# Optimization experiments

Hardware: AMD Instinct MI355X
Metric: run time of the kernel (lower is better)

The kernel has to match this reference:

```python
"""Hybrid YOCO-style decoder trunk: causal multi-scale pooling layers, then dilated sliding-window attention layers over one shared K/V.

Inputs:
  x (BATCH, SEQ, D_MODEL) float32 residual stream; c (BATCH, D_MODEL) float32 per-sequence conditioning vector.
  Learned parameters are listed in setup_inputs().
Output:
  (BATCH, SEQ, D_MODEL) float32, the final-RMSNormed residual stream after DEPTH layers.

Layers 0..DEPTH//2-1 use the multi-scale pooling mixer. After the last of them (including its channel mixer) one
K/V set for all dilation branches is projected from the residual stream. Every later layer attends to that K/V with
its own query and output projections. Every layer ends with a gated FFN that has a causal depthwise convolution.
Every sub-layer uses RMSNorm pre-normalisation with adaLN shift/scale from c and an adaLN gate on the residual add.
"""
import math
import jax, jax.numpy as jnp
from jax import lax
import numpy as np

D_MODEL = 1024
BATCH = 8
SEQ = 4096
DEPTH = 4

N_POOL_LAYERS = DEPTH // 2
N_ATTN_LAYERS = DEPTH - N_POOL_LAYERS
POOL_WINDOWS = (2, 4, 8, 16)
N_POOL_GROUPS = len(POOL_WINDOWS)
POOL_GROUP_DIM = D_MODEL // N_POOL_GROUPS
BRANCHES = ((128, 1), (512, 4), (2048, 16))
N_BRANCHES = len(BRANCHES)
HEAD_DIM = 64
N_HEADS = D_MODEL // HEAD_DIM
D_ATTN = N_HEADS * HEAD_DIM
ATTN_BLOCK = 128
D_FF = 2816
CONV_WIDTH = 3
EPS = 1e-6
ADA_SCALE = 0.5


def _rmsnorm(x, g):
    x32 = x.astype(jnp.float32)
    y = x32 * lax.rsqrt(jnp.mean(x32 * x32, axis=-1, keepdims=True) + EPS)
    return (y * g.astype(jnp.float32)).astype(x.dtype)


def _modulate(h, shift, scale):
    return h * (1 + scale[:, None, :]) + shift[:, None, :]


def _alibi_slopes(n):
    """Standard ALiBi geometric slopes for n heads, sorted from steepest to shallowest."""
    def pow2(m):
        start = 2.0 ** (-(2.0 ** -(math.log2(m) - 3)))
        return [start ** (i + 1) for i in range(m)]
    if math.log2(n).is_integer():
        s = pow2(n)
    else:
        c = 2 ** math.floor(math.log2(n))
        s = pow2(c) + pow2(2 * c)[0::2][: n - c]
    s = np.asarray(s, dtype=np.float32)
    return -np.sort(-s)


def _pool_mixer(h, w_in, w_grp, scale, w_out):
    """Causal multi-scale pooling: per channel group, trailing mean over w positions minus the token itself."""
    b, s, _ = h.shape
    u = (h @ w_in).reshape(b, s, N_POOL_GROUPS, POOL_GROUP_DIM)
    u32 = u.astype(jnp.float32)
    csum = jnp.cumsum(u32, axis=1)
    t = jnp.arange(s)
    outs = []
    for g, w in enumerate(POOL_WINDOWS):
        cs = csum[:, :, g]
        lag = jnp.pad(cs, ((0, 0), (w, 0), (0, 0)))[:, :s]
        count = jnp.minimum(t + 1, w).astype(jnp.float32)[None, :, None]
        pooled = (cs - lag) / count - u32[:, :, g]
        outs.append(jnp.einsum('bsc,cd->bsd', pooled.astype(h.dtype), w_grp[g]))
    y = jnp.concatenate(outs, axis=-1) * scale
    return y @ w_out


def _causal_dwconv(a, w, bias):
    """Causal depthwise convolution over positions. a: (B, S, F); w: (CONV_WIDTH, F); bias: (F,)."""
    s = a.shape[1]
    ap = jnp.pad(a, ((0, 0), (CONV_WIDTH - 1, 0), (0, 0)))
    y = bias
    for k in range(CONV_WIDTH):
        y = y + ap[:, k:k + s] * w[k]
    return y


def _conv_ffn(h, w_up, conv_w, conv_b, w_down):
    a, v = jnp.split(h @ w_up, 2, axis=-1)
    a = _causal_dwconv(a, conv_w, conv_b)
    return (jax.nn.silu(a) * v) @ w_down


def _dilated_branch(q, k, v, window, dilation, slopes):
    """One dilation branch with causal ALiBi attention.

    Each query at position t attends to keys t, t-d, t-2d, ... , t-window.
    Keys are gathered by stride, splitting positions into d residue classes, and each strided
    subsequence gets a banded causal window of window//d steps, evaluated in blocks of ATTN_BLOCK
    queries against the previous and current key blocks.
    q, k, v: (B, S, H, hd); slopes: (H,). Returns out (B, S, H, hd) and log-denominator (B, S, H).
    """
    b, s, h, dh = q.shape
    n_steps = window // dilation
    blk = max(ATTN_BLOCK, n_steps)
    sub_len = s // dilation
    nb = -(-sub_len // blk)
    sub_pad = nb * blk

    def to_sub(t):
        t = t.reshape(b, sub_len, dilation, h, dh).transpose(0, 2, 1, 3, 4).reshape(b * dilation, sub_len, h, dh)
        return jnp.pad(t, ((0, 0), (0, sub_pad - sub_len), (0, 0), (0, 0)))

    def with_prev(t):
        tb = t.reshape(-1, nb, blk, h, dh)
        prev = jnp.pad(tb, ((0, 0), (1, 0), (0, 0), (0, 0), (0, 0)))[:, :nb]
        return jnp.concatenate([prev, tb], axis=2)

    qb = to_sub(q).reshape(-1, nb, blk, h, dh)
    kb = with_prev(to_sub(k))
    vb = with_prev(to_sub(v))

    scores = jnp.einsum('bnqhd,bnkhd->bnhqk', qb, kb).astype(jnp.float32) * (dh ** -0.5)
    qi = jnp.arange(blk)[:, None] + blk
    ki = jnp.arange(2 * blk)[None, :]
    delta = qi - ki
    key_idx = jnp.arange(nb)[:, None] * blk + jnp.arange(2 * blk)[None, :] - blk
    valid = ((delta >= 0) & (delta <= n_steps))[None] & (key_idx >= 0)[:, None, :]
    bias = -slopes[:, None, None] * (delta * dilation).astype(jnp.float32)[None]
    scores = jnp.where(valid[None, :, None], scores + bias[None, None], -jnp.inf)
    lse = jax.nn.logsumexp(scores, axis=-1)
    p = jnp.exp(scores - lse[..., None])
    out = jnp.einsum('bnhqk,bnkhd->bnqhd', p.astype(v.dtype), vb)

    out = out.reshape(b, dilation, sub_pad, h, dh)[:, :, :sub_len]
    out = out.transpose(0, 2, 1, 3, 4).reshape(b, s, h, dh)
    lse = lse.transpose(0, 1, 3, 2).reshape(b, dilation, sub_pad, h)[:, :, :sub_len]
    lse = lse.transpose(0, 2, 1, 3).reshape(b, s, h)
    return out, lse


def _dilated_attention(h, kv, w_q, w_o, slopes):
    """Mixture of dilations: per head slot, branch outputs weighted by their softmax denominators.

    h: (B, S, D); kv: (B, S, 2, N_BRANCHES, H, hd) shared; slopes: (N_BRANCHES, H).
    """
    b, s, _ = h.shape
    q = (h @ w_q).reshape(b, s, N_BRANCHES, N_HEADS, HEAD_DIM)
    outs, lses = [], []
    for g, (window, dil) in enumerate(BRANCHES):
        o, l = _dilated_branch(q[:, :, g], kv[:, :, 0, g], kv[:, :, 1, g], window, dil, slopes[g])
        outs.append(o)
        lses.append(l)
    wts = jax.nn.softmax(jnp.stack(lses, axis=0), axis=0)
    o = jnp.sum(wts[..., None] * jnp.stack(outs, axis=0).astype(jnp.float32), axis=0)
    return o.reshape(b, s, D_ATTN).astype(h.dtype) @ w_o


def setup_inputs(seed: int = 0) -> dict:
    key = jax.random.key(seed)
    ks = jax.random.split(key, 24)

    def nrm(k, shape, scale):
        return jax.random.normal(k, shape, jnp.float32) * scale

    D, F, G = D_MODEL, D_FF, N_BRANCHES
    return {
        "x": nrm(ks[0], (BATCH, SEQ, D), 1.0),
        "c": nrm(ks[1], (BATCH, D), 1.0),
        "ada_w": nrm(ks[2], (DEPTH, D, 6 * D), ADA_SCALE * D ** -0.5),
        "ada_b": nrm(ks[3], (DEPTH, 6 * D), 0.02),
        "norm1_g": 1.0 + nrm(ks[4], (DEPTH, D), 0.05),
        "norm2_g": 1.0 + nrm(ks[5], (DEPTH, D), 0.05),
        "pool_w_in": nrm(ks[6], (N_POOL_LAYERS, D, D), D ** -0.5),
        "pool_w_grp": nrm(ks[7], (N_POOL_LAYERS, N_POOL_GROUPS, POOL_GROUP_DIM, POOL_GROUP_DIM), POOL_GROUP_DIM ** -0.5),
        "pool_scale": 1.0 + nrm(ks[8], (N_POOL_LAYERS, D), 0.1),
        "pool_w_out": nrm(ks[9], (N_POOL_LAYERS, D, D), D ** -0.5),
        "kv_norm_g": 1.0 + nrm(ks[10], (D,), 0.05),
        "kv_ada_w": nrm(ks[11], (D, 2 * D), ADA_SCALE * D ** -0.5),
        "kv_ada_b": nrm(ks[12], (2 * D,), 0.02),
        "w_kv": nrm(ks[13], (D, 2 * G * D_ATTN), D ** -0.5),
        "attn_w_q": nrm(ks[14], (N_ATTN_LAYERS, D, G * D_ATTN), D ** -0.5),
        "attn_w_o": nrm(ks[15], (N_ATTN_LAYERS, D_ATTN, D), D_ATTN ** -0.5),
        "ffn_w_up": nrm(ks[16], (DEPTH, D, 2 * F), D ** -0.5),
        "ffn_conv_w": nrm(ks[17], (DEPTH, CONV_WIDTH, F), CONV_WIDTH ** -0.5),
        "ffn_conv_b": nrm(ks[18], (DEPTH, F), 0.02),
        "ffn_w_down": nrm(ks[19], (DEPTH, F, D), F ** -0.5),
        "final_g": 1.0 + nrm(ks[20], (D,), 0.05),
    }


def reference(x, c, ada_w, ada_b, norm1_g, norm2_g, pool_w_in, pool_w_grp, pool_scale, pool_w_out,
              kv_norm_g, kv_ada_w, kv_ada_b, w_kv, attn_w_q, attn_w_o,
              ffn_w_up, ffn_conv_w, ffn_conv_b, ffn_w_down, final_g):
    b, s, _ = x.shape
    cond = jax.nn.silu(c)
    slopes = jnp.asarray(_alibi_slopes(N_BRANCHES * N_HEADS)).reshape(N_BRANCHES, N_HEADS)
    kv = None
    for layer in range(DEPTH):
        mod = cond @ ada_w[layer] + ada_b[layer]
        sh1, sc1, g1, sh2, sc2, g2 = jnp.split(mod, 6, axis=-1)
        h = _modulate(_rmsnorm(x, norm1_g[layer]), sh1, sc1)
        if layer < N_POOL_LAYERS:
            y = _pool_mixer(h, pool_w_in[layer], pool_w_grp[layer], pool_scale[layer], pool_w_out[layer])
        else:
            if layer == N_POOL_LAYERS:
                kv_shift, kv_scale = jnp.split(cond @ kv_ada_w + kv_ada_b, 2, axis=-1)
                hkv = _modulate(_rmsnorm(x, kv_norm_g), kv_shift, kv_scale)
                kv = (hkv @ w_kv).reshape(b, s, 2, N_BRANCHES, N_HEADS, HEAD_DIM)
            j = layer - N_POOL_LAYERS
            y = _dilated_attention(h, kv, attn_w_q[j], attn_w_o[j], slopes)
        x = x + g1[:, None, :] * y
        h = _modulate(_rmsnorm(x, norm2_g[layer]), sh2, sc2)
        x = x + g2[:, None, :] * _conv_ffn(h, ffn_w_up[layer], ffn_conv_w[layer], ffn_conv_b[layer], ffn_w_down[layer])
    return _rmsnorm(x, final_g)
```

## Files before the change

kernel.hip:

```cpp
#include <hip/hip_runtime.h>
#include <hip/hip_cooperative_groups.h>
#include <cstdio>
#include <cstdint>
#include <cmath>
namespace cg = cooperative_groups;

#define LAS __attribute__((address_space(3)))
typedef unsigned short bf16_t;
typedef short bf16x8 __attribute__((ext_vector_type(8)));
typedef short s16x4 __attribute__((ext_vector_type(4)));
typedef float f32x4 __attribute__((ext_vector_type(4)));
typedef float f32x16 __attribute__((ext_vector_type(16)));
typedef unsigned u32x4 __attribute__((ext_vector_type(4)));
typedef unsigned u32x2 __attribute__((ext_vector_type(2)));

constexpr int SEQ = 4096, DM = 1024, NB = 8, MTOT = NB * SEQ, FF = 2816, NUP = 2 * FF, DEPTH = 4;
constexpr int MC = 16384;
constexpr float EPS = 1e-6f;
constexpr float LOG2E = 1.4426950408889634f;
constexpr int NTHREADS = 512, NWAVES = 8;
constexpr int LDS_BYTES = 147456;

constexpr size_t MiB = 1u << 20;
constexpr size_t WS_MOD = 0;
// ... 252 lines not shown
            PG8_WAIT_V(8); PG8_WAIT_L(0); PG8_BAR; PG8_MMA(0, 0, At, B0); PG8_MMA(0, 1, At, B1); PG8_BAR; PG8_SCHED;
            PG8_LDA(At, 1, 1); PG8_STAGE(PG8_SB(1, 0), b3, voffB); PG8_STAGE(PG8_SB(1, 1), b3 + hstepB, voffB); PG8_STAGE(PG8_SA(1, 0), a3, voffA);
            PG8_WAIT_V(8); PG8_WAIT_L(0); PG8_BAR; PG8_MMA(1, 0, At, B0); PG8_MMA(1, 1, At, B1); PG8_BAR; PG8_SCHED;
        }
        if (wr == 0) PG8_BAR;
        E(acc, cur, wr, wc, fr, fq);
        if (!has_next) break;
#pragma unroll
        for (int a = 0; a < 2; ++a)
#pragma unroll
            for (int b = 0; b < 2; ++b)
#pragma unroll
                for (int m = 0; m < 4; ++m)
#pragma unroll
                    for (int n = 0; n < 2; ++n) acc[a][b][m][n] = (f32x4){0.f, 0.f, 0.f, 0.f};
        cur = nxt; cA = nA; cB = nB; ++ui;
        if (wr == 1) PG8_BAR;
    }
    PG8_WAIT_V(0);
    PG8_BAR;
#undef PG8_SA
#undef PG8_SB
#undef PG8_STAGE
#undef PG8_LDA
#undef PG8_LDB
#undef PG8_MMA
#undef PG8_WAIT_V
#undef PG8_WAIT_L
#undef PG8_BAR
#undef PG8_SCHED
#undef PG8_BASEA
#undef PG8_BASEB
}
}

struct Ctx { LAS unsigned char* lds; int tid, lane, wave, bid, G; };
__device__ __forceinline__ Ctx relaunder(const Ctx& F0) { Ctx F = F0; int t = threadIdx.x; asm volatile("" : "+v"(t)); F.tid = t; F.lane = t & 63; F.wave = __builtin_amdgcn_readfirstlane(t >> 6); return F; }

template <bool AVPERM>
__device__ __forceinline__ void transpose_item(const float* W, int K, int N, bf16_t* WT, int row_off, LAS float* scr, int item, int lane) {
    const int nblk = N / 32, kb = item / nblk, nb = item % nblk, k0 = 64 * kb, n0 = 32 * nb;
    const int d0 = AVPERM ? (n0 < FF ? (n0 >> 7) * 256 + (n0 & 127) : ((n0 - FF) >> 7) * 256 + 128 + ((n0 - FF) & 127)) : n0;
    float wv[32];
#pragma unroll
    for (int i = 0; i < 32; ++i) { const int kk = 2 * i + (lane >> 5); wv[i] = W[(size_t)(k0 + kk) * N + n0 + (lane & 31)]; }
#pragma unroll
    for (int i = 0; i < 32; ++i) { const int kk = 2 * i + (lane >> 5); scr[kk * 33 + (lane & 31)] = wv[i]; }
    LDS_WAIT(); asm volatile("" ::: "memory");
    const int c = lane & 7;
#pragma unroll
    for (int j = 0; j < 4; ++j) { const int n = (lane >> 3) + 8 * j; const LAS float* s = scr + (8 * c) * 33 + n;
        u32x4 o; o.x = pk2(s[0 * 33], s[1 * 33]); o.y = pk2(s[2 * 33], s[3 * 33]); o.z = pk2(s[4 * 33], s[5 * 33]); o.w = pk2(s[6 * 33], s[7 * 33]);
        *(u32x4*)(WT + (size_t)(row_off + d0 + n) * K + k0 + 8 * c) = o; }
    LDS_WAIT(); asm volatile("" ::: "memory");
}
template <bool AVPERM = false>
__device__ __forceinline__ void transpose_matrix(const Ctx& F0, const float* W, int K, int N, bf16_t* WT, int row_off) {
    const Ctx F = relaunder(F0);
    LAS float* scr = (LAS float*)(F.lds + F.wave * 16384);
    const int gw = F.bid * NWAVES + F.wave, NGW = F.G * NWAVES, items = (K / 64) * (N / 32);
    for (int it = gw; it < items; it += NGW) transpose_item<AVPERM>(W, K, N, WT, row_off, scr, it, F.lane);
}

__device__ __forceinline__ void unpack8(const u32x4 w, float (&f)[8]) { f[0] = bflo(w.x); f[1] = bfhi(w.x); f[2] = bflo(w.y); f[3] = bfhi(w.y); f[4] = bflo(w.z); f[5] = bfhi(w.z); f[6] = bflo(w.w); f[7] = bfhi(w.w); }
__device__ __forceinline__ u32x4 pack8(const float (&f)[8]) { u32x4 w; w.x = pk2(f[0], f[1]); w.y = pk2(f[2], f[3]); w.z = pk2(f[4], f[5]); w.w = pk2(f[6], f[7]); return w; }

__device__ __forceinline__ void fold_pool_weights(const Ctx& F0, const float* wgrp, const float* pscale, const float* wout, bf16_t* WT) {
    const Ctx F = relaunder(F0);
    LAS float* WgS = (LAS float*)F.lds;
    LAS float* WoS = WgS + 4096;
    __syncthreads();
    for (int t = F.bid; t < 512; t += F.G) {
        const int L = t >> 8, kt = (t >> 4) & 15, nt = t & 15, k0 = kt * 64, n0 = nt * 64, g = k0 >> 8;
        const float* Wg = wgrp + (size_t)(L * 4 + g) * 65536 + (size_t)(k0 & 255) * 256;
        const float* Wo = wout + (size_t)L * DM * DM + (size_t)(g * 256) * DM + n0;
        const float* sc = pscale + L * DM + g * 256;
        const int n = F.tid & 63, kg = F.tid >> 6;
        float acc[8];
#pragma unroll
        for (int e = 0; e < 8; ++e) acc[e] = 0.f;
        for (int j0 = 0; j0 < 256; j0 += 64) {
#pragma unroll
            for (int i = 0; i < 8; ++i) { const int idx = F.tid + NTHREADS * i, r = idx >> 6, c = idx & 63;
                WgS[r * 64 + c] = Wg[(size_t)r * 256 + j0 + c];
                WoS[r * 64 + c] = Wo[(size_t)(j0 + r) * DM + c] * sc[j0 + r]; }
            __syncthreads();
#pragma unroll 8
            for (int j = 0; j < 64; ++j) { const float b = WoS[j * 64 + n];
#pragma unroll
                for (int e = 0; e < 8; ++e) acc[e] += WgS[(8 * kg + e) * 64 + j] * b; }
            __syncthreads();
        }
        *(u32x4*)(WT + (size_t)L * DM * DM + (size_t)(n0 + n) * DM + k0 + 8 * kg) = pack8(acc);
    }
}

__device__ __forceinline__ void mod_phase(const Ctx& F0, const float* c, const float* ada_w, const float* ada_b, const float* kv_ada_w, const float* kv_ada_b, float* mod, float* kvmod) {
    const Ctx F = relaunder(F0);
    LAS float* condT = (LAS float*)(F.lds + 131072 - 49152);
    LAS float* part = condT + 8192;
    __syncthreads();
    for (int i = F.tid; i < 8192; i += NTHREADS) { const int b = i >> 10, k = i & 1023; const float v = c[i]; condT[k * 8 + b] = v / (1.f + __expf(-v)); }
    __syncthreads();
    for (int it = F.bid; it < 416; it += F.G) {
        const float* W; const float* bias; float* outp; int N, cb;
        if (it < 384) { const int L = it / 96; cb = it % 96; W = ada_w + (size_t)L * 1024 * 6144; N = 6144; bias = ada_b + L * 6144; outp = mod + (size_t)L * 8 * 6144; }
        else { cb = it - 384; W = kv_ada_w; N = 2048; bias = kv_ada_b; outp = kvmod; }
        const int cl = F.tid & 63, kq = F.tid >> 6, col = cb * 64 + cl;
        float a0 = 0.f, a1 = 0.f, a2 = 0.f, a3 = 0.f, a4 = 0.f, a5 = 0.f, a6 = 0.f, a7 = 0.f;
#pragma unroll 16
        for (int k = kq * 128; k < kq * 128 + 128; ++k) {
            const float w = W[(size_t)k * N + col]; const f32x4 c0 = *(const LAS f32x4*)(condT + k * 8), c1 = *(const LAS f32x4*)(condT + k * 8 + 4);
            a0 += w * c0[0]; a1 += w * c0[1]; a2 += w * c0[2]; a3 += w * c0[3]; a4 += w * c1[0]; a5 += w * c1[1]; a6 += w * c1[2]; a7 += w * c1[3];
        }
        part[(kq * 8 + 0) * 64 + cl] = a0; part[(kq * 8 + 1) * 64 + cl] = a1; part[(kq * 8 + 2) * 64 + cl] = a2; part[(kq * 8 + 3) * 64 + cl] = a3;
        part[(kq * 8 + 4) * 64 + cl] = a4; part[(kq * 8 + 5) * 64 + cl] = a5; part[(kq * 8 + 6) * 64 + cl] = a6; part[(kq * 8 + 7) * 64 + cl] = a7;
        __syncthreads();
        { const int b = F.tid >> 6; float s = bias[cb * 64 + cl];
#pragma unroll
          for (int q = 0; q < 8; ++q) s += part[(q * 8 + b) * 64 + cl];
          outp[(size_t)b * N + cb * 64 + cl] = s; }
        __syncthreads();
    }
}

template <bool XBF16>
__device__ __forceinline__ void norm_phase(const Ctx& F0, const void* Xv, bf16_t* H, const float* g, const float* shift, const float* scale, int bstride, int row0, int nrows) {
    const Ctx F = relaunder(F0);
    const int gw = F.bid * NWAVES + F.wave, NGW = F.G * NWAVES;
    const int rpw = (nrows + NGW - 1) / NGW;
    int r = row0 + gw * rpw; const int rend = min(row0 + nrows, r + rpw);
    int curb = -1; f32x4 gs[4], shv[4];
    for (; r < rend; ++r) {
        const int b = r >> 12;
        if (b != curb) { curb = b;
#pragma unroll
            for (int j = 0; j < 4; ++j) { const int col = 4 * F.lane + 256 * j; const f32x4 gg = *(const f32x4*)(g + col), sc = *(const f32x4*)(scale + (size_t)b * bstride + col);
                gs[j] = gg * (sc + 1.f); shv[j] = *(const f32x4*)(shift + (size_t)b * bstride + col); } }
        f32x4 v[4]; float ss = 0.f;
        if (XBF16) { const u32x2* xr = (const u32x2*)((const bf16_t*)Xv + (size_t)r * DM) + F.lane;
#pragma unroll
            for (int j = 0; j < 4; ++j) { const u32x2 w = xr[64 * j]; v[j] = (f32x4){bflo(w.x), bfhi(w.x), bflo(w.y), bfhi(w.y)}; } }
        else { const f32x4* xr = (const f32x4*)((const float*)Xv + (size_t)r * DM) + F.lane;
#pragma unroll
            for (int j = 0; j < 4; ++j) v[j] = xr[64 * j]; }
#pragma unroll
        for (int j = 0; j < 4; ++j) ss += (v[j].x * v[j].x + v[j].y * v[j].y) + (v[j].z * v[j].z + v[j].w * v[j].w);
        const float rstd = 1.f / sqrtf(wave_sum(ss) * (1.f / DM) + EPS);
        u32x2* o8 = (u32x2*)(H + (size_t)(r - row0) * DM) + F.lane;
#pragma unroll
        for (int j = 0; j < 4; ++j) { const f32x4 y = v[j] * rstd * gs[j] + shv[j]; u32x2 w; w.x = pk2(y.x, y.y); w.y = pk2(y.z, y.w); o8[64 * j] = w; }
    }
}
__device__ __forceinline__ void norm_dual_phase(const Ctx& F0, const bf16_t* X, bf16_t* Ha, const float* ga, const float* shift_a, const float* scale_a, int bstride_a,
                                                bf16_t* Hb, const float* gb, const float* shift_b, const float* scale_b, int bstride_b, int row0, int nrows) {
    const Ctx F = relaunder(F0);
    const int gw = F.bid * NWAVES + F.wave, NGW = F.G * NWAVES;
    const int rpw = (nrows + NGW - 1) / NGW;
    int r = row0 + gw * rpw; const int rend = min(row0 + nrows, r + rpw);
    int curb = -1; f32x4 gsa[4], sha[4], gsb[4], shb[4];
    for (; r < rend; ++r) {
        const int b = r >> 12;
        if (b != curb) { curb = b;
#pragma unroll
            for (int j = 0; j < 4; ++j) { const int col = 4 * F.lane + 256 * j;
                gsa[j] = *(const f32x4*)(ga + col) * (*(const f32x4*)(scale_a + (size_t)b * bstride_a + col) + 1.f); sha[j] = *(const f32x4*)(shift_a + (size_t)b * bstride_a + col);
                gsb[j] = *(const f32x4*)(gb + col) * (*(const f32x4*)(scale_b + (size_t)b * bstride_b + col) + 1.f); shb[j] = *(const f32x4*)(shift_b + (size_t)b * bstride_b + col); } }
        f32x4 v[4]; float ss = 0.f;
        const u32x2* xr = (const u32x2*)(X + (size_t)r * DM) + F.lane;
#pragma unroll
        for (int j = 0; j < 4; ++j) { const u32x2 w = xr[64 * j]; v[j] = (f32x4){bflo(w.x), bfhi(w.x), bflo(w.y), bfhi(w.y)}; }
#pragma unroll
        for (int j = 0; j < 4; ++j) ss += (v[j].x * v[j].x + v[j].y * v[j].y) + (v[j].z * v[j].z + v[j].w * v[j].w);
        const float rstd = 1.f / sqrtf(wave_sum(ss) * (1.f / DM) + EPS);
        u32x2* oa = (u32x2*)(Ha + (size_t)(r - row0) * DM) + F.lane; u32x2* ob = (u32x2*)(Hb + (size_t)(r - row0) * DM) + F.lane;
#pragma unroll
        for (int j = 0; j < 4; ++j) { const f32x4 xn = v[j] * rstd; const f32x4 ya = xn * gsa[j] + sha[j], yb = xn * gsb[j] + shb[j];
            u32x2 wa; wa.x = pk2(ya.x, ya.y); wa.y = pk2(ya.z, ya.w); oa[64 * j] = wa;
            u32x2 wb; wb.x = pk2(yb.x, yb.y); wb.y = pk2(yb.z, yb.w); ob[64 * j] = wb; }
    }
}
__device__ __forceinline__ void final_norm_phase(const Ctx& F0, const bf16_t* Xs, int soff, float* out, const float* g, int r0, int r1) {
    const Ctx F = relaunder(F0);
    const int gw = F.bid * NWAVES + F.wave, NGW = F.G * NWAVES;
    f32x4 gs[4];
#pragma unroll
    for (int j = 0; j < 4; ++j) gs[j] = *(const f32x4*)(g + 4 * F.lane + 256 * j);
    for (int r = r0 + gw; r < r1; r += NGW) {
        const u32x2* xr = (const u32x2*)(Xs + (size_t)(r - soff) * DM) + F.lane;
        f32x4 v[4]; float ss = 0.f;
#pragma unroll
        for (int j = 0; j < 4; ++j) { const u32x2 w = xr[64 * j]; v[j] = (f32x4){bflo(w.x), bfhi(w.x), bflo(w.y), bfhi(w.y)}; ss += (v[j].x * v[j].x + v[j].y * v[j].y) + (v[j].z * v[j].z + v[j].w * v[j].w); }
        const float rstd = 1.f / sqrtf(wave_sum(ss) * (1.f / DM) + EPS);
        f32x4* orow = (f32x4*)(out + (size_t)r * DM) + F.lane;
#pragma unroll
        for (int j = 0; j < 4; ++j) orow[64 * j] = v[j] * rstd * gs[j];
    }
}
__device__ __forceinline__ void copy_rows_phase(const Ctx& F0, const bf16_t* src, bf16_t* dst, int nrows) {
    const Ctx F = relaunder(F0);
    const int gw = F.bid * NWAVES + F.wave, NGW = F.G * NWAVES;
    for (int r = gw; r < nrows; r += NGW) { const u32x4* s = (const u32x4*)(src + (size_t)r * DM) + F.lane; u32x4* d = (u32x4*)(dst + (size_t)r * DM) + F.lane; d[0] = s[0]; d[64] = s[64]; }
}
__device__ __forceinline__ void pool_phase(const Ctx& F0, const bf16_t* U, bf16_t* PB) {
    const Ctx F = relaunder(F0);
    const int nitems = (MTOT / 32) * 128;
    for (int it = F.bid * NTHREADS + F.tid; it < nitems; it += F.G * NTHREADS) {
        const int rb = it >> 7, ch = it & 127, t0 = rb * 32, col = ch * 8, w = 2 << (col >> 8), st0 = t0 & 4095;
        float sum[8];
#pragma unroll
        for (int e = 0; e < 8; ++e) sum[e] = 0.f;
        for (int j = 1; j <= w; ++j) if (st0 - j >= 0) { float f[8]; unpack8(*(const u32x4*)(U + (size_t)(t0 - j) * DM + col), f);
#pragma unroll
            for (int e = 0; e < 8; ++e) sum[e] += f[e]; }
        for (int i = 0; i < 32; ++i) {
            const int t = t0 + i, st = st0 + i; float ut[8]; unpack8(*(const u32x4*)(U + (size_t)t * DM + col), ut);
#pragma unroll
            for (int e = 0; e < 8; ++e) sum[e] += ut[e];
            if (st >= w) { float f[8]; unpack8(*(const u32x4*)(U + (size_t)(t - w) * DM + col), f);
#pragma unroll
                for (int e = 0; e < 8; ++e) sum[e] -= f[e]; }
            const float inv = 1.f / (float)min(st + 1, w); float o[8];
#pragma unroll
            for (int e = 0; e < 8; ++e) o[e] = sum[e] * inv - ut[e];
            *(u32x4*)(PB + (size_t)t * DM + col) = pack8(o);
        }
    }
}

template <class Sched>
__device__ __forceinline__ void conv_fix_units(const Ctx& F0, const Sched& S, bf16_t* G, const float* cw, const float* cb, const float* halo, const float* raw0, int row0) {
    const Ctx F = relaunder(F0);
    pg8::Unit u;
    for (int i = 0; S.next(i, u); ++i) {
        const int tile = u.pm;
        if (F.tid < 352) {
            const int col = F.tid * 8;
            const bool seq0 = (((row0 + tile * 256) & 4095) == 0);
            float h254[8], h255[8];
#pragma unroll
            for (int e = 0; e < 8; ++e) { h254[e] = 0.f; h255[e] = 0.f; }
            if (!seq0) { const float* hp = halo + ((size_t)(tile - 1) * 2) * FF + col;
#pragma unroll
                for (int e = 0; e < 8; ++e) { h254[e] = hp[e]; h255[e] = hp[FF + e]; } }
            const float* rp = raw0 + ((size_t)tile * 2) * NUP + col;
            float o0[8], o1[8];
#pragma unroll
            for (int e = 0; e < 8; ++e) { const float a0 = rp[e], v0 = rp[FF + e], a1 = rp[NUP + e], v1 = rp[NUP + FF + e];
                const float w0 = cw[col + e], w1 = cw[FF + col + e], w2 = cw[2 * FF + col + e], bb = cb[col + e];
                const float y0 = bb + w0 * h254[e] + w1 * h255[e] + w2 * a0, y1 = bb + w0 * h255[e] + w1 * a0 + w2 * a1;
                o0[e] = y0 / (1.f + __expf(-y0)) * v0; o1[e] = y1 / (1.f + __expf(-y1)) * v1; }
            *(u32x4*)(G + (size_t)(tile * 256) * FF + col) = pack8(o0); *(u32x4*)(G + (size_t)(tile * 256 + 1) * FF + col) = pack8(o1);
        }
    }
    asm volatile("s_waitcnt vmcnt(0)" ::: "memory");
    __syncthreads();
}

__device__ __forceinline__ int crow(int r, int hi) { return (r & 3) + 8 * (r >> 2) + 4 * hi; }
__device__ __forceinline__ void attn_phase(const Ctx& F0, bf16_t* Qc, const bf16_t* KVc, float* LSE) {
    const Ctx F = relaunder(F0);
    LAS unsigned char* lds = F.lds;
    const int tid = F.tid, lane = F.lane, wid = F.wave, q = lane & 31, hi = lane >> 5;
    constexpr size_t MAT = (size_t)MC * 1024;
    constexpr int VOFF = 49152, NUNITS = 3072;
    const int q4 = (lane & 15) >> 2, p4 = lane & 3, dc16 = (lane >> 4) & 1;
    const int slot_l = tid >> 3, c_l = tid & 7;
    u32x4 kreg[6], vreg[6]; bf16x8 qn[4];
#define ATT_DECODE(u, h, rb, g, sh, prow0, has_prev) const int h = (u) & 15, rb = ((u) >> 4) & 63, g = (u) >> 10, sh = 2 * g, prow0 = rb * 256; const bool has_prev = ((prow0 & ((4096 >> sh) - 1)) != 0)
#define ATT_ISSUE(u) do { ATT_DECODE(u, h_, rb_, g_, sh_, prow0_, hp_); \
        const bf16_t* Kg_ = KVc + (size_t)g_ * MAT + (size_t)h_ * MC * 64 + c_l * 8; const bf16_t* Vg_ = KVc + (size_t)(3 + g_) * MAT + (size_t)h_ * MC * 64 + c_l * 8; \
        _Pragma("unroll") for (int i = 0; i < 6; ++i) if (hp_ || i >= 2) { const long prow = (long)prow0_ - 128 + slot_l + 64 * i; kreg[i] = *(const u32x4*)(Kg_ + prow * 64); vreg[i] = *(const u32x4*)(Vg_ + prow * 64); } \
        const bf16_t* Qw_ = Qc + (size_t)g_ * MAT + ((size_t)h_ * MC + prow0_ + 32 * wid + q) * 64; \
        _Pragma("unroll") for (int s = 0; s < 4; ++s) qn[s] = *(const bf16x8*)(Qw_ + 16 * s + 8 * hi); } while (0)
    int u = F.bid;
    if (u < NUNITS) ATT_ISSUE(u);
    while (u < NUNITS) {
        ATT_DECODE(u, h, rb, g, sh, prow0, has_prev);
        bf16_t* Qw = Qc + (size_t)g * MAT + ((size_t)h * MC + prow0 + 32 * wid + q) * 64;
        bf16x8 qf[4];
#pragma unroll
        for (int s = 0; s < 4; ++s) qf[s] = qn[s];
#pragma unroll
        for (int i = 0; i < 6; ++i) if (has_prev || i >= 2) { const int slot = slot_l + 64 * i;
            *(LAS u32x4*)(lds + slot * 128 + ((c_l ^ ((slot >> 1) & 7)) << 4)) = kreg[i];
            *(LAS u32x4*)(lds + VOFF + slot * 128 + ((c_l << 4) ^ (((slot >> 1) & 1) << 6))) = vreg[i]; }
        __syncthreads();
        const int un = u + F.G;
        if (un < NUNITS) ATT_ISSUE(un);
        const int ii = g * 16 + h; const float ee = ii < 32 ? 0.125f * (float)(ii + 1) : 4.0f + 0.25f * (float)(ii - 31);
        const float slope2 = exp2f(-ee) * (float)(1 << sh) * LOG2E;
        float mx = -INFINITY, lsum = 0.f;
        f32x16 o0 = {0.f, 0.f, 0.f, 0.f, 0.f, 0.f, 0.f, 0.f, 0.f, 0.f, 0.f, 0.f, 0.f, 0.f, 0.f, 0.f}, o1 = o0;
        f32x16 cf;
#pragma unroll
        for (int r = 0; r < 16; ++r) cf[r] = slope2 * (float)crow(r, hi);
        const int qq = q - 4 * hi;
        const int i0 = has_prev ? 0 : (wid < 4 ? 4 - wid : 0);
#define ATT_TILE(i, MASKLO, MASKHI) do { \
            const int sb = 32 * wid + 32 * (i); \
            const float base = -slope2 * (float)(q + 128 - 32 * (i)); \
            f32x16 a; \
            _Pragma("unroll") for (int r = 0; r < 16; ++r) a[r] = cf[r] + base; \
            { const int slot = sb + q; \
              _Pragma("unroll") for (int s = 0; s < 4; ++s) { const int c = 2 * s + hi; const bf16x8 kf = *(const LAS bf16x8*)(lds + slot * 128 + ((c ^ ((slot >> 1) & 7)) << 4)); \
                  a = __builtin_amdgcn_mfma_f32_32x32x16_bf16(kf, qf[s], a, 0, 0, 0); } } \
            if (MASKHI) { _Pragma("unroll") for (int r = 0; r < 16; ++r) if (crow(r, 0) > qq) a[r] = -INFINITY; }     \
            if (MASKLO) { _Pragma("unroll") for (int r = 0; r < 16; ++r) if (crow(r, 0) < qq) a[r] = -INFINITY; }     \
            float tmax = fmaxf(fmaxf(a[0], a[1]), fmaxf(a[2], a[3])); \
            _Pragma("unroll") for (int r = 4; r < 16; r += 4) tmax = fmaxf(tmax, fmaxf(fmaxf(a[r], a[r + 1]), fmaxf(a[r + 2], a[r + 3]))); \
            tmax = fmaxf(tmax, __shfl_xor(tmax, 32)); \
            if (__any(tmax > mx)) { const float mnew = fmaxf(mx, tmax); const float alpha = __builtin_amdgcn_exp2f(mx - mnew); mx = mnew; lsum *= alpha; \
                _Pragma("unroll") for (int r = 0; r < 16; ++r) { o0[r] *= alpha; o1[r] *= alpha; } } \
            float ps = 0.f; \
            _Pragma("unroll") for (int r = 0; r < 16; ++r) { const float p = __builtin_amdgcn_exp2f(a[r] - mx); a[r] = p; ps += p; } \
            lsum += ps; \
            _Pragma("unroll") for (int s2 = 0; s2 < 2; ++s2) { \
                u32x4 pw; pw.x = cvt_pk_bf16(a[8 * s2 + 0], a[8 * s2 + 1]); pw.y = cvt_pk_bf16(a[8 * s2 + 2], a[8 * s2 + 3]); \
                pw.z = cvt_pk_bf16(a[8 * s2 + 4], a[8 * s2 + 5]); pw.w = cvt_pk_bf16(a[8 * s2 + 6], a[8 * s2 + 7]); \
                const bf16x8 pf = __builtin_bit_cast(bf16x8, pw); \
                const int slotA = sb + 16 * s2 + 4 * hi + q4; \
                _Pragma("unroll") for (int dh = 0; dh < 2; ++dh) { \
                    const int colb = (32 * dh + 16 * dc16 + 4 * p4) * 2; \
                    const int addr = VOFF + slotA * 128 + (colb ^ (((slotA >> 1) & 1) << 6)); \
                    const s16x4 lo = __builtin_bit_cast(s16x4, __builtin_amdgcn_ds_read_tr16_b64_v4i16((LAS s16x4*)(lds + addr))); \
                    const s16x4 hh = __builtin_bit_cast(s16x4, __builtin_amdgcn_ds_read_tr16_b64_v4i16((LAS s16x4*)(lds + addr + 1024))); \
                    const bf16x8 vf = (bf16x8){lo[0], lo[1], lo[2], lo[3], hh[0], hh[1], hh[2], hh[3]}; \
                    if (dh == 0) o0 = __builtin_amdgcn_mfma_f32_32x32x16_bf16(vf, pf, o0, 0, 0, 0); \
                    else o1 = __builtin_amdgcn_mfma_f32_32x32x16_bf16(vf, pf, o1, 0, 0, 0); } } \
        } while (0)
        ATT_TILE(4, false, true);
        for (int i = 3; i >= 1 && i >= i0; --i) ATT_TILE(i, false, false);
        if (i0 == 0) ATT_TILE(0, true, false);
#undef ATT_TILE
        lsum += __shfl_xor(lsum, 32);
        const float inv = 1.f / lsum;
#pragma unroll
        for (int rq = 0; rq < 4; ++rq) {
            u32x2 w0; w0.x = cvt_pk_bf16(o0[4 * rq + 0] * inv, o0[4 * rq + 1] * inv); w0.y = cvt_pk_bf16(o0[4 * rq + 2] * inv, o0[4 * rq + 3] * inv);
            u32x2 w1; w1.x = cvt_pk_bf16(o1[4 * rq + 0] * inv, o1[4 * rq + 1] * inv); w1.y = cvt_pk_bf16(o1[4 * rq + 2] * inv, o1[4 * rq + 3] * inv);
            *(u32x2*)(Qw + 8 * rq + 4 * hi) = w0; *(u32x2*)(Qw + 32 + 8 * rq + 4 * hi) = w1;
        }
        if (hi == 0) LSE[((size_t)g * MC + prow0 + 32 * wid + q) * 16 + h] = mx + log2f(lsum);
        __syncthreads();
        u = un;
    }
#undef ATT_DECODE
#undef ATT_ISSUE
}
__device__ __forceinline__ void merge_phase(const Ctx& F0, const bf16_t* Oc, const float* LSE, bf16_t* OM) {
    const Ctx F = relaunder(F0);
    const int gw = F.bid * NWAVES + F.wave, NGW = F.G * NWAVES;
    constexpr size_t MAT = (size_t)MC * 1024;
    const int col = F.lane * 16, h = F.lane >> 2;
    for (int r = gw; r < MC; r += NGW) {
        const int tt = r & 4095, bb = r & ~4095;
        int pr[3]; float l[3];
#pragma unroll
        for (int g = 0; g < 3; ++g) { const int sh = 2 * g; pr[g] = bb + ((tt & ((1 << sh) - 1)) << (12 - sh)) + (tt >> sh); l[g] = LSE[((size_t)g * MC + pr[g]) * 16 + h]; }
        const float mx = fmaxf(l[0], fmaxf(l[1], l[2]));
        float w[3]; w[0] = exp2f(l[0] - mx); w[1] = exp2f(l[1] - mx); w[2] = exp2f(l[2] - mx);
        const float inv = 1.f / (w[0] + w[1] + w[2]);
        float acc[16];
#pragma unroll
        for (int e = 0; e < 16; ++e) acc[e] = 0.f;
#pragma unroll
        for (int g = 0; g < 3; ++g) { const bf16_t* p = Oc + (size_t)g * MAT + ((size_t)h * MC + pr[g]) * 64 + (F.lane & 3) * 16; float f0[8], f1[8]; unpack8(*(const u32x4*)p, f0); unpack8(*(const u32x4*)(p + 8), f1);
            const float wg = w[g] * inv;
#pragma unroll
            for (int e = 0; e < 8; ++e) { acc[e] += wg * f0[e]; acc[8 + e] += wg * f1[e]; } }
        float o0[8], o1[8];
#pragma unroll
        for (int e = 0; e < 8; ++e) { o0[e] = acc[e]; o1[e] = acc[8 + e]; }
        bf16_t* op = OM + (size_t)r * DM + col; *(u32x4*)op = pack8(o0); *(u32x4*)(op + 8) = pack8(o1);
    }
}

#define XB_TMO      128
#define XB_XCNT(j)  (256  + 64 * (j))
#define XB_XSUB(j)  (1280 + 64 * (j))
#define XB_XGEN(j)  (2304 + 64 * (j))
#define XB_TOP      3328
#define XB_TOPGEN   3392
#define XCD_BAR_WORDS 3456
#define XB_SPIN_CAP (1u << 18)
__device__ __forceinline__ unsigned xb_ld(unsigned* p)              { return __hip_atomic_load(p, __ATOMIC_RELAXED, __HIP_MEMORY_SCOPE_AGENT); }
__device__ __forceinline__ unsigned xb_add(unsigned* p, unsigned v) { return __hip_atomic_fetch_add(p, v, __ATOMIC_RELAXED, __HIP_MEMORY_SCOPE_AGENT); }
__device__ __forceinline__ unsigned xb_xcc_id() { return (unsigned)__builtin_amdgcn_s_getreg((3 << 11) | 20) & 0xFu; }
#define XB_SPIN(cond, bar) do { unsigned _sp = 0; while (cond) { __builtin_amdgcn_s_sleep(1); \
    if ((++_sp & 255u) == 0u) { if (xb_ld(&(bar)[XB_TMO])) break; if (_sp > XB_SPIN_CAP) { atomicAdd(&(bar)[XB_TMO], 1u); break; } } } } while (0)
struct XcdBarrier { unsigned* bar; unsigned x; volatile LAS unsigned* st; };
__device__ __forceinline__ XcdBarrier xcd_barrier_post(unsigned* bar, volatile LAS unsigned* st) {
    XcdBarrier b; b.bar = bar; b.x = xb_xcc_id(); b.st = st;
    if (threadIdx.x == 0) (void)xb_add(&bar[XB_XCNT(b.x)], 1u);
    return b;
}
__device__ __forceinline__ void xcd_barrier_complete(unsigned* bar, unsigned x, unsigned& nloc, unsigned& nx) {
    const unsigned G = gridDim.x * gridDim.y * gridDim.z;
    unsigned sum, cnt, mine, sp = 0u;
    for (;;) {
        sum = 0u; cnt = 0u; mine = 0u;
#pragma unroll
        for (unsigned j = 0; j < 16; ++j) { const unsigned c = xb_ld(&bar[XB_XCNT(j)]); sum += c; cnt += (c > 0u) ? 1u : 0u; mine = (j == x) ? c : mine; }
        if (sum == G) break;
        __builtin_amdgcn_s_sleep(1);
        if ((++sp & 255u) == 0u) { if (xb_ld(&bar[XB_TMO])) break; if (sp > XB_SPIN_CAP) { atomicAdd(&bar[XB_TMO], 1u); break; } }
    }
    nloc = mine > 0u ? mine : 1u; nx = cnt > 0u ? cnt : 1u;
}
__device__ __forceinline__ void xcd_barrier(const XcdBarrier& b) {
    asm volatile("s_waitcnt vmcnt(0)" ::: "memory");
    __syncthreads();
    int t0_ = threadIdx.x; asm volatile("" : "+v"(t0_));
    if (t0_ == 0) {
        unsigned* bar = b.bar; unsigned bx = b.x; asm volatile("" : "+s"(bx));
        __builtin_amdgcn_s_waitcnt(0);
        unsigned nloc = b.st[0], nx = b.st[1];
        if (nloc == 0u) { xcd_barrier_complete(bar, bx, nloc, nx); b.st[0] = nloc; b.st[1] = nx; }
        const unsigned old = xb_add(&bar[XB_XSUB(bx)], 1u);
        const unsigned gen = old / nloc;
        if (old + 1u == (gen + 1u) * nloc) {
            __builtin_amdgcn_fence(__ATOMIC_RELEASE, "agent");
            asm volatile("s_waitcnt vmcnt(0)" ::: "memory");
            const unsigned og = xb_add(&bar[XB_TOP], 1u);
            const unsigned tg = og / nx;
            if (og + 1u == (tg + 1u) * nx) xb_add(&bar[XB_TOPGEN], 1u);
            else XB_SPIN(xb_ld(&bar[XB_TOPGEN]) == tg, bar);
            __builtin_amdgcn_fence(__ATOMIC_ACQUIRE, "agent");
            xb_add(&bar[XB_XGEN(bx)], 1u);
            asm volatile("s_waitcnt vmcnt(0)" ::: "memory");
        } else {
            XB_SPIN(xb_ld(&bar[XB_XGEN(bx)]) == gen, bar);
            __builtin_amdgcn_fence(__ATOMIC_ACQUIRE, "agent");
            asm volatile("s_waitcnt vmcnt(0)" ::: "memory");
        }
    }
    __syncthreads();
}

struct Args { const float* in[21]; float* out; unsigned char* ws; };
enum { I_X = 0, I_C, I_ADAW, I_ADAB, I_N1G, I_N2G, I_PWIN, I_PWGRP, I_PSCALE, I_PWOUT, I_KVNG, I_KVADAW, I_KVADAB, I_WKV, I_WQ, I_WO, I_WUP, I_CONVW, I_CONVB, I_WDN, I_FING };

__global__ void __launch_bounds__(NTHREADS, 2) mega_fwd(Args a) {
    extern __shared__ __attribute__((aligned(16))) unsigned char lds_raw[];
    cg::grid_group grid = cg::this_grid();
    Ctx F; F.lds = (LAS unsigned char*)lds_raw; F.tid = threadIdx.x; F.lane = F.tid & 63; F.wave = __builtin_amdgcn_readfirstlane(F.tid >> 6); F.bid = blockIdx.x; F.G = gridDim.x;
    unsigned char* ws = a.ws;
    float* mod = (float*)(ws + WS_MOD); float* kvmod = (float*)(ws + WS_KVMOD);
    bf16_t* X = (bf16_t*)((unsigned char*)a.out + 64 * MiB);
    float* halo = (float*)(ws + WS_HALO); float* raw0 = (float*)(ws + WS_RAW0);
    LAS float* xch = (LAS float*)(F.lds + 131072 + 4096);
#define GSYNC_CG() do { asm volatile("s_waitcnt vmcnt(0)" ::: "memory"); grid.sync(); __builtin_amdgcn_fence(__ATOMIC_ACQUIRE, "agent"); } while (0)
#define GSYNC() xcd_barrier(bar)
    volatile LAS unsigned* MISC = (volatile LAS unsigned*)(F.lds + 131072 + 320);
    if (F.tid < 32) MISC[F.tid] = 0u;
    unsigned* barw = (unsigned*)(ws + WS_BAR);
    __syncthreads();

    for (int L = 0; L < 2; ++L) {
        transpose_matrix(F, a.in[I_PWIN] + (size_t)L * DM * DM, DM, DM, (bf16_t*)(ws + WA_WIN) + (size_t)L * DM * DM, 0);
        transpose_matrix<true>(F, a.in[I_WUP] + (size_t)L * DM * NUP, DM, NUP, (bf16_t*)(ws + WA_WUP) + (size_t)L * DM * NUP, 0);
        transpose_matrix(F, a.in[I_WDN] + (size_t)L * FF * DM, FF, DM, (bf16_t*)(ws + WA_WDN) + (size_t)L * FF * DM, 0);
    }
    fold_pool_weights(F, a.in[I_PWGRP], a.in[I_PSCALE], a.in[I_PWOUT], (bf16_t*)(ws + WA_WOUT));
    mod_phase(F, a.in[I_C], a.in[I_ADAW], a.in[I_ADAB], a.in[I_KVADAW], a.in[I_KVADAB], mod, kvmod);
    const XcdBarrier bar = xcd_barrier_post(barw, MISC + 8);
    if (a.ws == nullptr) GSYNC_CG();
    GSYNC();

    for (int L = 0; L < 2; ++L) {
        const float* modL = mod + (size_t)L * 8 * 6144;
        bf16_t* H = (bf16_t*)(ws + WA_H); bf16_t* U = (bf16_t*)(ws + WA_U); bf16_t* PB = (bf16_t*)(ws + WA_PB); bf16_t* AV = (bf16_t*)(ws + WA_AV);
        if (L == 0) norm_phase<false>(F, a.in[I_X], H, a.in[I_N1G] + L * DM, modL + 0, modL + 1024, 6144, 0, MTOT);
        else norm_phase<true>(F, X, H, a.in[I_N1G] + L * DM, modL + 0, modL + 1024, 6144, 0, MTOT);
        GSYNC();
        { pg8::Gemm g{H, (bf16_t*)(ws + WA_WIN) + (size_t)L * DM * DM, MTOT, DM, DM, DM, DM, 0}; pg8::StaticOrder S; S.init(MTOT, DM, F.G, F.bid);
          pg8::EpiBf16 E{U, DM, nullptr}; pg8::gemm_phase(F.lds, g, S, E); }
        GSYNC();
        pool_phase(F, U, PB);
        GSYNC();
        { pg8::Gemm g{PB, (bf16_t*)(ws + WA_WOUT) + (size_t)L * DM * DM, MTOT, DM, DM, DM, DM, 0}; pg8::StaticOrder S; S.init(MTOT, DM, F.G, F.bid);
          if (L == 0) { pg8::EpiResid<true> E{a.in[I_X], nullptr, X, modL + 2048, 0}; pg8::gemm_phase(F.lds, g, S, E); }
          else { pg8::EpiResid<false> E{nullptr, X, X, modL + 2048, 0}; pg8::gemm_phase(F.lds, g, S, E); } }
        GSYNC();
        norm_phase<true>(F, X, H, a.in[I_N2G] + L * DM, modL + 3072, modL + 4096, 6144, 0, MTOT);
        GSYNC();
        { pg8::Gemm g{H, (bf16_t*)(ws + WA_WUP) + (size_t)L * DM * NUP, MTOT, NUP, DM, DM, DM, 0}; pg8::StaticOrder S; S.init(MTOT, NUP, F.G, F.bid);
          pg8::EpiConvGate E{AV, a.in[I_CONVW] + (size_t)L * 3 * FF, a.in[I_CONVB] + (size_t)L * FF, halo, raw0, xch}; pg8::gemm_phase(F.lds, g, S, E); }
        GSYNC();
        { pg8::Gemm g{AV, (bf16_t*)(ws + WA_WDN) + (size_t)L * FF * DM, MTOT, DM, FF, FF, FF, 0}; pg8::StaticOrder S; S.init(MTOT, DM, F.G, F.bid);
          conv_fix_units(F, S, AV, a.in[I_CONVW] + (size_t)L * 3 * FF, a.in[I_CONVB] + (size_t)L * FF, halo, raw0, 0);
          pg8::EpiResid<false> E{nullptr, X, X, modL + 5120, 0}; pg8::gemm_phase(F.lds, g, S, E); }
        GSYNC();
    }

    transpose_matrix(F, a.in[I_WKV], DM, 6144, (bf16_t*)(ws + WB_WKV), 0);
    for (int j = 0; j < 2; ++j) {
        transpose_matrix(F, a.in[I_WQ] + (size_t)j * DM * 3072, DM, 3072, (bf16_t*)(ws + WB_WQ) + (size_t)j * DM * 3072, 0);
        transpose_matrix(F, a.in[I_WO] + (size_t)j * DM * DM, DM, DM, (bf16_t*)(ws + WB_WO) + (size_t)j * DM * DM, 0);
        transpose_matrix<true>(F, a.in[I_WUP] + (size_t)(2 + j) * DM * NUP, DM, NUP, (bf16_t*)(ws + WB_WUP) + (size_t)j * DM * NUP, 0);
        transpose_matrix(F, a.in[I_WDN] + (size_t)(2 + j) * FF * DM, FF, DM, (bf16_t*)(ws + WB_WDN) + (size_t)j * FF * DM, 0);
    }
    __syncthreads();

    for (int c = 0; c < 2; ++c) {
        const int row0 = c * MC;
        bf16_t* H = (bf16_t*)(ws + WB_H); bf16_t* KVc = (bf16_t*)(ws + WB_KV); bf16_t* Qc = (bf16_t*)(ws + WB_Q); bf16_t* AV = (bf16_t*)(ws + WB_AV); float* LSE = (float*)(ws + WB_LSE);
        bf16_t* H2 = (bf16_t*)(ws + WB_H2);
        { const float* mod2 = mod + (size_t)2 * 8 * 6144;
          norm_dual_phase(F, X, H, a.in[I_KVNG], kvmod + 0, kvmod + 1024, 2048, H2, a.in[I_N1G] + 2 * DM, mod2 + 0, mod2 + 1024, 6144, row0, MC); }
        GSYNC();
        { pg8::Gemm g{H, (bf16_t*)(ws + WB_WKV), MC, 6144, DM, DM, DM, 0}; pg8::StaticOrder S; S.init(MC, 6144, F.G, F.bid);
          pg8::EpiQKV E{KVc, (size_t)MC * 1024, 1.0f}; pg8::gemm_phase(F.lds, g, S, E); }
        { pg8::Gemm g{H2, (bf16_t*)(ws + WB_WQ), MC, 3072, DM, DM, DM, 0}; pg8::StaticOrder S; S.init(MC, 3072, F.G, F.bid);
          pg8::EpiQKV E{Qc, (size_t)MC * 1024, 0.125f * LOG2E}; pg8::gemm_phase(F.lds, g, S, E); }
        GSYNC();
        for (int j = 0; j < 2; ++j) {
            const int L = 2 + j; const float* modL = mod + (size_t)L * 8 * 6144;
            if (j == 1) {
                norm_phase<true>(F, X, H, a.in[I_N1G] + L * DM, modL + 0, modL + 1024, 6144, row0, MC);
                GSYNC();
                { pg8::Gemm g{H, (bf16_t*)(ws + WB_WQ) + (size_t)j * DM * 3072, MC, 3072, DM, DM, DM, 0}; pg8::StaticOrder S; S.init(MC, 3072, F.G, F.bid);
                  pg8::EpiQKV E{Qc, (size_t)MC * 1024, 0.125f * LOG2E}; pg8::gemm_phase(F.lds, g, S, E); }
                GSYNC();
            }
            attn_phase(F, Qc, KVc, LSE);
            GSYNC();
            merge_phase(F, Qc, LSE, H);
            GSYNC();
            { pg8::Gemm g{H, (bf16_t*)(ws + WB_WO) + (size_t)j * DM * DM, MC, DM, DM, DM, DM, 0}; pg8::StaticOrder S; S.init(MC, DM, F.G, F.bid);
              pg8::EpiResid<false> E{nullptr, X, X, modL + 2048, row0}; pg8::gemm_phase(F.lds, g, S, E); }
            GSYNC();
            norm_phase<true>(F, X, H, a.in[I_N2G] + L * DM, modL + 3072, modL + 4096, 6144, row0, MC);
            GSYNC();
            { pg8::Gemm g{H, (bf16_t*)(ws + WB_WUP) + (size_t)j * DM * NUP, MC, NUP, DM, DM, DM, 0}; pg8::StaticOrder S; S.init(MC, NUP, F.G, F.bid);
              pg8::EpiConvGate E{AV, a.in[I_CONVW] + (size_t)L * 3 * FF, a.in[I_CONVB] + (size_t)L * FF, halo, raw0, xch}; pg8::gemm_phase(F.lds, g, S, E); }
            GSYNC();
            { pg8::Gemm g{AV, (bf16_t*)(ws + WB_WDN) + (size_t)j * FF * DM, MC, DM, FF, FF, FF, 0}; pg8::StaticOrder S; S.init(MC, DM, F.G, F.bid);
              conv_fix_units(F, S, AV, a.in[I_CONVW] + (size_t)L * 3 * FF, a.in[I_CONVB] + (size_t)L * FF, halo, raw0, row0);
              bf16_t* Xo = (c == 1 && j == 1) ? (bf16_t*)(ws + WS_XTAIL) - (size_t)MC * DM : X;
              pg8::EpiResid<false> E{nullptr, X, Xo, modL + 5120, row0}; pg8::gemm_phase(F.lds, g, S, E); }
            GSYNC();
        }
    }
    final_norm_phase(F, X, 0, a.out, a.in[I_FING], 0, MC);
    GSYNC();
    final_norm_phase(F, (const bf16_t*)(ws + WS_XTAIL), MC, a.out, a.in[I_FING], MC, MTOT);
}

extern "C" void kernel_launch(void* const* d_in, const int* in_sizes, int n_in, void* d_out, int out_size, void* d_ws, size_t ws_size, hipStream_t stream) {
    static int grid = 0;
    if (grid == 0) {
        int dev = 0, cus = 0, per_cu = 0;
        if (n_in != 21 || out_size != MTOT * DM || ws_size < 512 * MiB) { fprintf(stderr, "kernel_launch: unexpected problem (n_in %d, out %d, ws %zu)\n", n_in, out_size, ws_size); grid = -1; return; }
        if (hipGetDevice(&dev) != hipSuccess || hipDeviceGetAttribute(&cus, hipDeviceAttributeMultiprocessorCount, dev) != hipSuccess) { grid = -1; return; }
        if (hipFuncSetAttribute((const void*)mega_fwd, hipFuncAttributeMaxDynamicSharedMemorySize, LDS_BYTES) != hipSuccess) { fprintf(stderr, "kernel_launch: hipFuncSetAttribute failed\n"); grid = -1; return; }
        if (hipOccupancyMaxActiveBlocksPerMultiprocessor(&per_cu, (const void*)mega_fwd, NTHREADS, LDS_BYTES) != hipSuccess || per_cu < 1) { fprintf(stderr, "kernel_launch: occupancy query says %d\n", per_cu); per_cu = 1; }
        (void)hipGetLastError();
        grid = cus;
    }
    if (grid < 0) return;
    Args a{};
    for (int i = 0; i < 21; ++i) a.in[i] = (const float*)d_in[i];
    a.out = (float*)d_out; a.ws = (unsigned char*)d_ws;
    if (hipMemsetAsync((unsigned char*)d_ws + WS_BAR, 0, XCD_BAR_WORDS * 4, stream) != hipSuccess) { fprintf(stderr, "kernel_launch: memset of the barrier words failed\n"); return; }
    void* args[] = {&a};
    hipError_t e = hipLaunchCooperativeKernel((const void*)mega_fwd, dim3(grid), dim3(NTHREADS), args, LDS_BYTES, stream);
    if (e != hipSuccess) fprintf(stderr, "kernel_launch: cooperative launch failed: %s (grid %d)\n", hipGetErrorString(e), grid);
}
```

Measured before the change: 4.650 ms.

## Fuse branch merge into last-branch attention pass and split dual norm

The attention phase is split into two passes. The first computes branches 0-1 and writes normalized outputs plus LSE. The second computes branch 2 and merges all three branches in its epilogue, reading the stored partial outputs and LSEs and writing the combined result directly into H. This drops the separate merge phase and one intermediate store/load of the third branch output. The fused dual-output norm is also replaced by two separate norm passes, which reads X twice. The second attention pass covers only 1024 units, so its load balance across blocks may be worse.

```diff
diff --git a/kernel.hip b/kernel.hip
--- a/kernel.hip
+++ b/kernel.hip
@@ -428,34 +428,6 @@
         for (int j = 0; j < 4; ++j) { const f32x4 y = v[j] * rstd * gs[j] + shv[j]; u32x2 w; w.x = pk2(y.x, y.y); w.y = pk2(y.z, y.w); o8[64 * j] = w; }
     }
 }
-__device__ __forceinline__ void norm_dual_phase(const Ctx& F0, const bf16_t* X, bf16_t* Ha, const float* ga, const float* shift_a, const float* scale_a, int bstride_a,
-                                                bf16_t* Hb, const float* gb, const float* shift_b, const float* scale_b, int bstride_b, int row0, int nrows) {
-    const Ctx F = relaunder(F0);
-    const int gw = F.bid * NWAVES + F.wave, NGW = F.G * NWAVES;
-    const int rpw = (nrows + NGW - 1) / NGW;
-    int r = row0 + gw * rpw; const int rend = min(row0 + nrows, r + rpw);
-    int curb = -1; f32x4 gsa[4], sha[4], gsb[4], shb[4];
-    for (; r < rend; ++r) {
-        const int b = r >> 12;
-        if (b != curb) { curb = b;
-#pragma unroll
-            for (int j = 0; j < 4; ++j) { const int col = 4 * F.lane + 256 * j;
-                gsa[j] = *(const f32x4*)(ga + col) * (*(const f32x4*)(scale_a + (size_t)b * bstride_a + col) + 1.f); sha[j] = *(const f32x4*)(shift_a + (size_t)b * bstride_a + col);
-                gsb[j] = *(const f32x4*)(gb + col) * (*(const f32x4*)(scale_b + (size_t)b * bstride_b + col) + 1.f); shb[j] = *(const f32x4*)(shift_b + (size_t)b * bstride_b + col); } }
-        f32x4 v[4]; float ss = 0.f;
-        const u32x2* xr = (const u32x2*)(X + (size_t)r * DM) + F.lane;
-#pragma unroll
-        for (int j = 0; j < 4; ++j) { const u32x2 w = xr[64 * j]; v[j] = (f32x4){bflo(w.x), bfhi(w.x), bflo(w.y), bfhi(w.y)}; }
-#pragma unroll
-        for (int j = 0; j < 4; ++j) ss += (v[j].x * v[j].x + v[j].y * v[j].y) + (v[j].z * v[j].z + v[j].w * v[j].w);
-        const float rstd = 1.f / sqrtf(wave_sum(ss) * (1.f / DM) + EPS);
-        u32x2* oa = (u32x2*)(Ha + (size_t)(r - row0) * DM) + F.lane; u32x2* ob = (u32x2*)(Hb + (size_t)(r - row0) * DM) + F.lane;
-#pragma unroll
-        for (int j = 0; j < 4; ++j) { const f32x4 xn = v[j] * rstd; const f32x4 ya = xn * gsa[j] + sha[j], yb = xn * gsb[j] + shb[j];
-            u32x2 wa; wa.x = pk2(ya.x, ya.y); wa.y = pk2(ya.z, ya.w); oa[64 * j] = wa;
-            u32x2 wb; wb.x = pk2(yb.x, yb.y); wb.y = pk2(yb.z, yb.w); ob[64 * j] = wb; }
-    }
-}
 __device__ __forceinline__ void final_norm_phase(const Ctx& F0, const bf16_t* Xs, int soff, float* out, const float* g, int r0, int r1) {
     const Ctx F = relaunder(F0);
     const int gw = F.bid * NWAVES + F.wave, NGW = F.G * NWAVES;
@@ -534,12 +506,13 @@
 }
 
 __device__ __forceinline__ int crow(int r, int hi) { return (r & 3) + 8 * (r >> 2) + 4 * hi; }
-__device__ __forceinline__ void attn_phase(const Ctx& F0, bf16_t* Qc, const bf16_t* KVc, float* LSE) {
+template <bool MERGE>
+__device__ __forceinline__ void attn_phase(const Ctx& F0, bf16_t* Qc, const bf16_t* KVc, float* LSE, bf16_t* OM, int u_lo, int u_hi) {
     const Ctx F = relaunder(F0);
     LAS unsigned char* lds = F.lds;
     const int tid = F.tid, lane = F.lane, wid = F.wave, q = lane & 31, hi = lane >> 5;
     constexpr size_t MAT = (size_t)MC * 1024;
-    constexpr int VOFF = 49152, NUNITS = 3072;
+    constexpr int VOFF = 49152;
     const int q4 = (lane & 15) >> 2, p4 = lane & 3, dc16 = (lane >> 4) & 1;
     const int slot_l = tid >> 3, c_l = tid & 7;
     u32x4 kreg[6], vreg[6]; bf16x8 qn[4];
@@ -549,7 +522,8 @@
         _Pragma("unroll") for (int i = 0; i < 6; ++i) if (hp_ || i >= 2) { const long prow = (long)prow0_ - 128 + slot_l + 64 * i; kreg[i] = *(const u32x4*)(Kg_ + prow * 64); vreg[i] = *(const u32x4*)(Vg_ + prow * 64); } \
         const bf16_t* Qw_ = Qc + (size_t)g_ * MAT + ((size_t)h_ * MC + prow0_ + 32 * wid + q) * 64; \
         _Pragma("unroll") for (int s = 0; s < 4; ++s) qn[s] = *(const bf16x8*)(Qw_ + 16 * s + 8 * hi); } while (0)
-    int u = F.bid;
+    const int NUNITS = u_hi;
+    int u = u_lo + F.bid;
     if (u < NUNITS) ATT_ISSUE(u);
     while (u < NUNITS) {
         ATT_DECODE(u, h, rb, g, sh, prow0, has_prev);
@@ -610,14 +584,36 @@
         if (i0 == 0) ATT_TILE(0, true, false);
 #undef ATT_TILE
         lsum += __shfl_xor(lsum, 32);
-        const float inv = 1.f / lsum;
-#pragma unroll
-        for (int rq = 0; rq < 4; ++rq) {
-            u32x2 w0; w0.x = cvt_pk_bf16(o0[4 * rq + 0] * inv, o0[4 * rq + 1] * inv); w0.y = cvt_pk_bf16(o0[4 * rq + 2] * inv, o0[4 * rq + 3] * inv);
-            u32x2 w1; w1.x = cvt_pk_bf16(o1[4 * rq + 0] * inv, o1[4 * rq + 1] * inv); w1.y = cvt_pk_bf16(o1[4 * rq + 2] * inv, o1[4 * rq + 3] * inv);
-            *(u32x2*)(Qw + 8 * rq + 4 * hi) = w0; *(u32x2*)(Qw + 32 + 8 * rq + 4 * hi) = w1;
-        }
-        if (hi == 0) LSE[((size_t)g * MC + prow0 + 32 * wid + q) * 16 + h] = mx + log2f(lsum);
+        if (!MERGE) {
+            const float inv = 1.f / lsum;
+#pragma unroll
+            for (int rq = 0; rq < 4; ++rq) {
+                u32x2 w0; w0.x = cvt_pk_bf16(o0[4 * rq + 0] * inv, o0[4 * rq + 1] * inv); w0.y = cvt_pk_bf16(o0[4 * rq + 2] * inv, o0[4 * rq + 3] * inv);
+                u32x2 w1; w1.x = cvt_pk_bf16(o1[4 * rq + 0] * inv, o1[4 * rq + 1] * inv); w1.y = cvt_pk_bf16(o1[4 * rq + 2] * inv, o1[4 * rq + 3] * inv);
+                *(u32x2*)(Qw + 8 * rq + 4 * hi) = w0; *(u32x2*)(Qw + 32 + 8 * rq + 4 * hi) = w1;
+            }
+            if (hi == 0) LSE[((size_t)g * MC + prow0 + 32 * wid + q) * 16 + h] = mx + log2f(lsum);
+        } else {
+            const int jq = 32 * wid + q, tt = 16 * jq + (rb & 15), bb0 = (rb >> 4) << 12;
+            const int pr0 = bb0 + tt, pr1 = bb0 + ((tt & 3) << 10) + (tt >> 2);
+            const float l0 = LSE[((size_t)pr0) * 16 + h], l1 = LSE[((size_t)MC + pr1) * 16 + h], l2 = mx + log2f(lsum);
+            const float mm = fmaxf(l0, fmaxf(l1, l2));
+            const float e0 = __builtin_amdgcn_exp2f(l0 - mm), e1 = __builtin_amdgcn_exp2f(l1 - mm), e2 = __builtin_amdgcn_exp2f(l2 - mm);
+            const float invs = 1.f / (e0 + e1 + e2), wa = e0 * invs, wb = e1 * invs, wc2 = e2 * invs / lsum;
+            const bf16_t* O0 = Qc + ((size_t)h * MC + pr0) * 64 + 4 * hi; const bf16_t* O1 = Qc + MAT + ((size_t)h * MC + pr1) * 64 + 4 * hi;
+            bf16_t* om = OM + (size_t)pr0 * DM + h * 64 + 4 * hi;
+#pragma unroll
+            for (int rq = 0; rq < 4; ++rq) {
+#pragma unroll
+                for (int dh = 0; dh < 2; ++dh) {
+                    const u32x2 a = *(const u32x2*)(O0 + 32 * dh + 8 * rq), b = *(const u32x2*)(O1 + 32 * dh + 8 * rq);
+                    const float s0 = dh == 0 ? o0[4 * rq + 0] : o1[4 * rq + 0], s1 = dh == 0 ? o0[4 * rq + 1] : o1[4 * rq + 1], s2 = dh == 0 ? o0[4 * rq + 2] : o1[4 * rq + 2], s3 = dh == 0 ? o0[4 * rq + 3] : o1[4 * rq + 3];
+                    u32x2 w; w.x = cvt_pk_bf16(wa * bflo(a.x) + wb * bflo(b.x) + wc2 * s0, wa * bfhi(a.x) + wb * bfhi(b.x) + wc2 * s1);
+                    w.y = cvt_pk_bf16(wa * bflo(a.y) + wb * bflo(b.y) + wc2 * s2, wa * bfhi(a.y) + wb * bfhi(b.y) + wc2 * s3);
+                    *(u32x2*)(om + 32 * dh + 8 * rq) = w;
+                }
+            }
+        }
         __syncthreads();
         u = un;
     }
@@ -784,7 +780,8 @@
         bf16_t* H = (bf16_t*)(ws + WB_H); bf16_t* KVc = (bf16_t*)(ws + WB_KV); bf16_t* Qc = (bf16_t*)(ws + WB_Q); bf16_t* AV = (bf16_t*)(ws + WB_AV); float* LSE = (float*)(ws + WB_LSE);
         bf16_t* H2 = (bf16_t*)(ws + WB_H2);
         { const float* mod2 = mod + (size_t)2 * 8 * 6144;
-          norm_dual_phase(F, X, H, a.in[I_KVNG], kvmod + 0, kvmod + 1024, 2048, H2, a.in[I_N1G] + 2 * DM, mod2 + 0, mod2 + 1024, 6144, row0, MC); }
+          norm_phase<true>(F, X, H, a.in[I_KVNG], kvmod + 0, kvmod + 1024, 2048, row0, MC);
+          norm_phase<true>(F, X, H2, a.in[I_N1G] + 2 * DM, mod2 + 0, mod2 + 1024, 6144, row0, MC); }
         GSYNC();
         { pg8::Gemm g{H, (bf16_t*)(ws + WB_WKV), MC, 6144, DM, DM, DM, 0}; pg8::StaticOrder S; S.init(MC, 6144, F.G, F.bid);
           pg8::EpiQKV E{KVc, (size_t)MC * 1024, 1.0f}; pg8::gemm_phase(F.lds, g, S, E); }
@@ -800,9 +797,9 @@
                   pg8::EpiQKV E{Qc, (size_t)MC * 1024, 0.125f * LOG2E}; pg8::gemm_phase(F.lds, g, S, E); }
                 GSYNC();
             }
-            attn_phase(F, Qc, KVc, LSE);
+            attn_phase<false>(F, Qc, KVc, LSE, H, 0, 2048);
             GSYNC();
-            merge_phase(F, Qc, LSE, H);
+            attn_phase<true>(F, Qc, KVc, LSE, H, 2048, 3072);
             GSYNC();
             { pg8::Gemm g{H, (bf16_t*)(ws + WB_WO) + (size_t)j * DM * DM, MC, DM, DM, DM, DM, 0}; pg8::StaticOrder S; S.init(MC, DM, F.G, F.bid);
               pg8::EpiResid<false> E{nullptr, X, X, modL + 2048, row0}; pg8::gemm_phase(F.lds, g, S, E); }
```

After: 4.649 ms. Within noise of the previous version (-0.0%).
